# Optimization experiments

Hardware: AMD Instinct MI355X
Metric: run time of the kernel (lower is better)

The kernel has to match this reference:

```python
"""Hybrid diffusion backbone (parallel head groups) over latent tokens with an un-noised context prefix.

Each of DEPTH layers:
  adaLN-modulated RMSNorm -> one combined input projection whose columns are partitioned into
    A: 2-D neighbourhood attention heads (8 x 128; 8x16 clamped grid window plus all context keys
       in one softmax; learned per-head 2-D relative position bias)
    B: Fourier mixing channel groups (4 x 128; real part of the 2-D DFT over positions x group channels)
    C: Hyena order-2 channels (512; centred width-3 short conv gates, two-sided implicit long filters
       applied through rfft / irfft with zero padding to 2L)
  -> per-group RMSNorm, concatenation over groups, one output projection, adaLN gate, residual add;
  adaLN-modulated RMSNorm -> gated MLP with a centred depthwise conv before the activation -> gate, residual.
Context tokens share all layer weights, are modulated by c_ctx and read only context tokens.

Inputs:  x (BATCH, SEQ, D_MODEL), c (BATCH, D_MODEL), ctx (BATCH, CTX_LEN, D_MODEL), c_ctx (D_MODEL,),
         per-layer weights stacked on a leading DEPTH axis.
Output:  (BATCH, SEQ, D_MODEL) latent stream after the final RMSNorm.
"""
import math
import jax
import jax.numpy as jnp
from jax import lax
import numpy as np

D_MODEL = 2048
BATCH = 2
SEQ = 16384
DEPTH = 4

GRID_W = 64
CTX_LEN = 256
D_MIX = D_MODEL
HEAD_DIM = 128
NA_WIDTH = D_MIX // 2
NA_HEADS = NA_WIDTH // HEAD_DIM
NA_KH = 8
NA_KW = 16
FN_WIDTH = D_MIX // 4
FN_GROUPS = 4
FN_GROUP_DIM = FN_WIDTH // FN_GROUPS
HY_WIDTH = D_MIX - NA_WIDTH - FN_WIDTH
HY_ORDER = 2
HY_BANDS = 16
HY_EMB = 1 + 2 * HY_BANDS
HY_FILTER_HIDDEN = 64
HY_FAST_DECAY = 0.3
HY_SLOW_DECAY = 1.5
HY_TARGET = 1e-2
HY_MIN_DECAY = math.log(HY_TARGET) / HY_SLOW_DECAY
HY_MAX_DECAY = math.log(HY_TARGET) / HY_FAST_DECAY
CONV_W = 3
D_FF = 11 * D_MODEL // 4
D_IN = 3 * NA_WIDTH + FN_WIDTH + (HY_ORDER + 1) * HY_WIDTH
N_MOD = 6
EPS = 1e-6


def rmsnorm(x, g):
    xf = x.astype(jnp.float32)
    y = xf * lax.rsqrt(jnp.mean(xf * xf, axis=-1, keepdims=True) + EPS)
    return (y * g.astype(jnp.float32)).astype(x.dtype)


def modulate(h, shift, scale):
    return h * (1 + scale) + shift


def dwconv_centred(x, w, b):
    L = x.shape[1]
    pad = CONV_W // 2
    xp = jnp.pad(x, ((0, 0), (pad, pad), (0, 0)))
    return sum(xp[:, j:j + L] * w[j] for j in range(CONV_W)) + b


def heads(t):
    return t.reshape(*t.shape[:-1], NA_HEADS, HEAD_DIM)


def split_projection(p):
    o1, o2, o3 = NA_WIDTH, 2 * NA_WIDTH, 3 * NA_WIDTH
    o4 = o3 + FN_WIDTH
    return p[..., :o1], p[..., o1:o2], p[..., o2:o3], p[..., o3:o4], p[..., o4:]


def neighbourhood_attention(q, k, v, kc, vc, rpb):
    B, L, H, Dh = q.shape
    rows = L // GRID_W
    kh = min(NA_KH, rows)
    n_loc = kh * NA_KW
    scale = Dh ** -0.5
    col = np.arange(GRID_W)
    col_start = np.clip(col - NA_KW // 2, 0, GRID_W - NA_KW)
    col_idx = col_start[:, None] + np.arange(NA_KW)[None, :]
    dcol = col_idx - col[:, None] + (NA_KW - 1)
    rpb_cols = rpb[:, :, dcol]
    kg = k.reshape(B, rows, GRID_W, H, Dh)
    vg = v.reshape(B, rows, GRID_W, H, Dh)
    q_rows = q.reshape(B, rows, GRID_W, H, Dh).transpose(1, 0, 2, 3, 4)

    def row_block(args):
        r, q_r = args
        r0 = jnp.clip(r - kh // 2, 0, rows - kh)
        k_rows = lax.dynamic_slice_in_dim(kg, r0, kh, axis=1)
        v_rows = lax.dynamic_slice_in_dim(vg, r0, kh, axis=1)
        k_win = jnp.take(k_rows, col_idx, axis=2)
        v_win = jnp.take(v_rows, col_idx, axis=2)
        drow = r0 + jnp.arange(kh) - r + (NA_KH - 1)
        bias = jnp.take(rpb_cols, drow, axis=1).transpose(0, 2, 1, 3)
        s_loc = jnp.einsum("bqhd,biqjhd->bhqij", q_r, k_win).astype(jnp.float32) * scale
        s_loc = s_loc + bias.astype(jnp.float32)
        s_ctx = jnp.einsum("bqhd,bchd->bhqc", q_r, kc).astype(jnp.float32) * scale
        s = jnp.concatenate([s_loc.reshape(B, H, GRID_W, n_loc), s_ctx], axis=-1)
        p = jax.nn.softmax(s, axis=-1).astype(v.dtype)
        p_loc = p[..., :n_loc].reshape(B, H, GRID_W, kh, NA_KW)
        return (jnp.einsum("bhqij,biqjhd->bqhd", p_loc, v_win)
                + jnp.einsum("bhqc,bchd->bqhd", p[..., n_loc:], vc))

    out = lax.map(row_block, (jnp.arange(rows), q_rows))
    return out.transpose(1, 0, 2, 3, 4).reshape(B, L, H * Dh)


def context_attention(qc, kc, vc):
    B, Lc, H, Dh = qc.shape
    s = jnp.einsum("bqhd,bkhd->bhqk", qc, kc).astype(jnp.float32) * (Dh ** -0.5)
    p = jax.nn.softmax(s, axis=-1).astype(vc.dtype)
    return jnp.einsum("bhqk,bkhd->bqhd", p, vc).reshape(B, Lc, H * Dh)


def fourier_mix(f):
    B, L, _ = f.shape
    fg = f.astype(jnp.float32).reshape(B, L, FN_GROUPS, FN_GROUP_DIM)
    y = jnp.fft.fft2(fg, axes=(1, 3), norm="ortho").real
    return y.reshape(B, L, FN_WIDTH).astype(f.dtype)


def hyena_kernel_spectrum(L, w1, b1, w2, b2, w3, freq):
    pos = jnp.arange(L, dtype=jnp.float32)[:, None]
    t = pos / max(L - 1, 1)
    bands = jnp.linspace(1e-4, HY_BANDS - 1, HY_BANDS, dtype=jnp.float32)
    ang = bands * (2.0 * math.pi / L) * pos
    z = jnp.concatenate([t, jnp.cos(ang), -jnp.sin(ang)], axis=-1)
    hdn = jnp.sin(freq * (z @ w1 + b1))
    hdn = jnp.sin(freq * (hdn @ w2 + b2))
    h = (hdn @ w3).astype(jnp.float32).reshape(L, HY_ORDER, 2, HY_WIDTH)
    deltas = jnp.linspace(HY_MIN_DECAY, HY_MAX_DECAY, HY_WIDTH, dtype=jnp.float32)
    h = h * jnp.exp(-t * jnp.abs(deltas))[:, None, None, :]
    hf, hb = h[:, :, 0], h[:, :, 1]
    kernel = jnp.concatenate([hf, jnp.zeros_like(hf[:1]), hb[:0:-1]], axis=0)
    return jnp.fft.rfft(kernel, axis=0)


def long_conv(z, k_spec, bias):
    L = z.shape[1]
    zf = z.astype(jnp.float32)
    y = jnp.fft.irfft(jnp.fft.rfft(zf, n=2 * L, axis=1) * k_spec, n=2 * L, axis=1)[:, :L]
    return (y + zf * bias).astype(z.dtype)


def hyena_mix(u, conv_w, conv_b, k_spec, bias):
    u = dwconv_centred(u, conv_w, conv_b)
    v, x1, x2 = jnp.split(u, HY_ORDER + 1, axis=-1)
    z = x1 * long_conv(v, k_spec[:, 0], bias[0])
    return x2 * long_conv(z, k_spec[:, 1], bias[1])


def merge_groups(a, f, hy, g):
    o1, o2 = NA_WIDTH, NA_WIDTH + FN_WIDTH
    return jnp.concatenate([rmsnorm(a, g[:o1]), rmsnorm(f, g[o1:o2]), rmsnorm(hy, g[o2:])], axis=-1)


def conv_gated_mlp(h, w_up, conv_w, conv_b, w_down):
    gate, up = jnp.split(h @ w_up, 2, axis=-1)
    return (jax.nn.gelu(dwconv_centred(gate, conv_w, conv_b), approximate=True) * up) @ w_down


def setup_inputs(seed: int = 0) -> dict:
    key = jax.random.key(seed)
    ks = jax.random.split(key, 26)

    def nrm(k, shape, s):
        return s * jax.random.normal(k, shape, dtype=jnp.float32)

    def gain(k, shape):
        return 1.0 + 0.02 * jax.random.normal(k, shape, dtype=jnp.float32)

    return {
        "x": nrm(ks[0], (BATCH, SEQ, D_MODEL), 1.0),
        "c": nrm(ks[1], (BATCH, D_MODEL), 1.0),
        "ctx": nrm(ks[2], (BATCH, CTX_LEN, D_MODEL), 1.0),
        "c_ctx": nrm(ks[3], (D_MODEL,), 1.0),
        "ada_w": nrm(ks[4], (DEPTH, D_MODEL, N_MOD * D_MODEL), 0.3 * D_MODEL ** -0.5),
        "ada_b": nrm(ks[5], (DEPTH, N_MOD * D_MODEL), 0.02),
        "norm1_g": gain(ks[6], (DEPTH, D_MODEL)),
        "norm2_g": gain(ks[7], (DEPTH, D_MODEL)),
        "w_in": nrm(ks[8], (DEPTH, D_MODEL, D_IN), D_MODEL ** -0.5),
        "na_rpb": nrm(ks[9], (DEPTH, NA_HEADS, 2 * NA_KH - 1, 2 * NA_KW - 1), 0.02),
        "hy_conv_w": nrm(ks[10], (DEPTH, CONV_W, (HY_ORDER + 1) * HY_WIDTH), CONV_W ** -0.5),
        "hy_conv_b": nrm(ks[11], (DEPTH, (HY_ORDER + 1) * HY_WIDTH), 0.02),
        "hy_w1": nrm(ks[12], (DEPTH, HY_EMB, HY_FILTER_HIDDEN), HY_EMB ** -0.5),
        "hy_b1": nrm(ks[13], (DEPTH, HY_FILTER_HIDDEN), 0.02),
        "hy_w2": nrm(ks[14], (DEPTH, HY_FILTER_HIDDEN, HY_FILTER_HIDDEN), HY_FILTER_HIDDEN ** -0.5),
        "hy_b2": nrm(ks[15], (DEPTH, HY_FILTER_HIDDEN), 0.02),
        "hy_w3": nrm(ks[16], (DEPTH, HY_FILTER_HIDDEN, HY_ORDER * 2 * HY_WIDTH), HY_FILTER_HIDDEN ** -0.5),
        "hy_freq": gain(ks[17], (DEPTH, HY_FILTER_HIDDEN)),
        "hy_bias": nrm(ks[18], (DEPTH, HY_ORDER, HY_WIDTH), 0.1),
        "mix_norm_g": gain(ks[19], (DEPTH, D_MIX)),
        "w_out": nrm(ks[20], (DEPTH, D_MIX, D_MODEL), D_MIX ** -0.5),
        "ffn_w_up": nrm(ks[21], (DEPTH, D_MODEL, 2 * D_FF), D_MODEL ** -0.5),
        "ffn_conv_w": nrm(ks[22], (DEPTH, CONV_W, D_FF), CONV_W ** -0.5),
        "ffn_conv_b": nrm(ks[23], (DEPTH, D_FF), 0.02),
        "ffn_w_down": nrm(ks[24], (DEPTH, D_FF, D_MODEL), D_FF ** -0.5),
        "final_norm_g": gain(ks[25], (D_MODEL,)),
    }


def reference(x, c, ctx, c_ctx, ada_w, ada_b, norm1_g, norm2_g, w_in, na_rpb,
              hy_conv_w, hy_conv_b, hy_w1, hy_b1, hy_w2, hy_b2, hy_w3, hy_freq, hy_bias,
              mix_norm_g, w_out, ffn_w_up, ffn_conv_w, ffn_conv_b, ffn_w_down, final_norm_g):
    L = x.shape[1]
    Lc = ctx.shape[1]
    xc = ctx
    s_lat = jax.nn.silu(c)
    s_ctx = jax.nn.silu(c_ctx)
    for l in range(DEPTH):
        update_ctx = l < DEPTH - 1
        mod = (s_lat @ ada_w[l] + ada_b[l])[:, None, :]
        sh1, sc1, g1, sh2, sc2, g2 = jnp.split(mod, N_MOD, axis=-1)
        mod_c = s_ctx @ ada_w[l] + ada_b[l]
        csh1, csc1, cg1, csh2, csc2, cg2 = jnp.split(mod_c, N_MOD, axis=-1)
        filt = (hy_w1[l], hy_b1[l], hy_w2[l], hy_b2[l], hy_w3[l], hy_freq[l])

        h = modulate(rmsnorm(x, norm1_g[l]), sh1, sc1)
        hc = modulate(rmsnorm(xc, norm1_g[l]), csh1, csc1)
        q, k, v, f, hy = split_projection(h @ w_in[l])
        if update_ctx:
            qc, kc, vc, fc, hyc = split_projection(hc @ w_in[l])
        else:
            kc, vc = jnp.split(hc @ w_in[l][:, NA_WIDTH:3 * NA_WIDTH], 2, axis=-1)
        kc_h, vc_h = heads(kc), heads(vc)
        a = neighbourhood_attention(heads(q), heads(k), heads(v), kc_h, vc_h, na_rpb[l])
        y = merge_groups(a, fourier_mix(f),
                         hyena_mix(hy, hy_conv_w[l], hy_conv_b[l], hyena_kernel_spectrum(L, *filt), hy_bias[l]),
                         mix_norm_g[l])
        x = x + g1 * (y @ w_out[l])
        if update_ctx:
            ac = context_attention(heads(qc), kc_h, vc_h)
            yc = merge_groups(ac, fourier_mix(fc),
                              hyena_mix(hyc, hy_conv_w[l], hy_conv_b[l], hyena_kernel_spectrum(Lc, *filt), hy_bias[l]),
                              mix_norm_g[l])
            xc = xc + cg1 * (yc @ w_out[l])

        ffn = (ffn_w_up[l], ffn_conv_w[l], ffn_conv_b[l], ffn_w_down[l])
        x = x + g2 * conv_gated_mlp(modulate(rmsnorm(x, norm2_g[l]), sh2, sc2), *ffn)
        if update_ctx:
            xc = xc + cg2 * conv_gated_mlp(modulate(rmsnorm(xc, norm2_g[l]), csh2, csc2), *ffn)
    return rmsnorm(x, final_norm_g)
```

## Files before the change

kernel.hip:

```cpp
#include <hip/hip_runtime.h>
#include <cstdio>
#include <cstdint>
namespace pg8 {
#define PG8_LAS __attribute__((address_space(3)))
typedef unsigned short bf16_t;
typedef short bf16x8 __attribute__((ext_vector_type(8)));
typedef float f32x4 __attribute__((ext_vector_type(4)));
typedef unsigned u32x4 __attribute__((ext_vector_type(4)));
constexpr int BM = 256, BK = 64, HALF = 128, HTB = HALF * BK * 2  , STAGE_BYTES = 8 * HTB, NXCD = 8, WGM = 8;

__host__ __device__ __forceinline__ int lds_byte(int r, int c) { const int st = (r >> 4) * 2 + (c >> 5), rr = r & 15, cc = c & 31, ob = rr * 64 + cc * 2; return st * 1024 + (ob ^ (((ob >> 9) & 1) << 5)); }
__host__ __device__ __forceinline__ void stage_rc(int b, int& R, int& C) { const int st = b / 1024, sb = b % 1024, swz = sb ^ (((sb >> 9) & 1) << 5); R = (st >> 1) * 16 + swz / 64; C = (st & 1) * 32 + (swz % 64) / 2; }
__host__ __device__ __forceinline__ int perm32(int rho) { const int n = rho >> 4, i = rho & 15; return 8 * (i >> 2) + 4 * n + (i & 3); }

struct Unit { int pm, pn, type; };

__device__ __forceinline__ void map_unit(int w, int nwg, int nM, int nN, Unit& u) {
    { const int q = nwg / NXCD, r = nwg % NXCD, xcd = w % NXCD, off = w / NXCD; w = (xcd < r ? xcd * (q + 1) : r * (q + 1) + (xcd - r) * q) + off; }
    const int nig = WGM * nN, gid = w / nig, fm = gid * WGM, gsz = (nM - fm) < WGM ? (nM - fm) : WGM;
    u.pm = fm + ((w % nig) % gsz); u.pn = (w % nig) / gsz;
}
struct Sched2 {
    int n1, nM1, nN1, n2, nM2, nN2, G, c; const char *A1, *B1, *A2, *B2; size_t tstep;
    __device__ __forceinline__ bool next(int i, Unit& u) const {
        const long L = (long)i * G + c;
        if (L < n1) { map_unit((int)L, n1, nM1, nN1, u); u.type = 0; return true; }
        if (L < n1 + n2) { map_unit((int)L - n1, n2, nM2, nN2, u); u.type = 1; return true; }
        return false;
    }
    __device__ __forceinline__ const char* a_ptr(const Unit& u) const { return (u.type ? A2 : A1) + (size_t)u.pm * tstep; }
    __device__ __forceinline__ const char* b_ptr(const Unit& u) const { return (u.type ? B2 : B1) + (size_t)u.pn * tstep; }
    __device__ __forceinline__ void a_ready(const Unit&) const {}
    __device__ __forceinline__ void done(const Unit&) const {}
};

__device__ __forceinline__ unsigned cvt_pk_bf16(float lo, float hi) { unsigned r; asm volatile("v_cvt_pk_bf16_f32 %0, %1, %2" : "=v"(r) : "v"(lo), "v"(hi)); return r; }
typedef float f32x2 __attribute__((ext_vector_type(2)));

template <class Epi, class Sched, bool ALIGN_EPI = false, bool SP2 = false>
__device__ __forceinline__ void gemm_phase(PG8_LAS unsigned char* lds, const int Kdim, const Sched& S, const Epi& E) {
    int tid_ = threadIdx.x; asm volatile("" : "+v"(tid_));
    const int tid = tid_, wid = __builtin_amdgcn_readfirstlane(tid >> 6), lane = tid & 63, wr = wid >> 2, wc = wid & 3, fr = lane & 15, fq = lane >> 4;
    const int K = Kdim, nt = K / BK;
    unsigned voffA[2], voffB[2];
#pragma unroll
    for (int i = 0; i < 2; ++i) { int R, C; stage_rc(tid * 16 + i * 8192, R, C); const int Rb = Epi::PERM ? ((R & ~31) + perm32(R & 31)) : R;
        voffA[i] = (unsigned)(R * K + C) * 2u; voffB[i] = (unsigned)(Rb * K + C) * 2u; }
    const size_t kstep = (size_t)(BK * 2);
    const size_t hstep = (size_t)HALF * K * 2;
    const size_t tstep = 2 * hstep;
    const unsigned ldsw = (unsigned)wid * 1024u;
    const int aoff = lds_byte(wr * 64 + fr, fq * 8), boff = lds_byte(wc * 32 + fr, fq * 8);
#define PG8_SA(b, h) (((b) * 2 + (h)) * HTB)
#define PG8_SB(b, h) ((4 + (b) * 2 + (h)) * HTB)
#define PG8_STAGE(bufoff, gbase, voff) do { _Pragma("unroll") for (int _i = 0; _i < 2; ++_i) \
        __builtin_amdgcn_global_load_lds((const unsigned*)((const char*)(gbase) + (voff)[_i]), (PG8_LAS unsigned*)(lds + (bufoff) + ldsw + _i * 8192), 16, 0, 0); } while (0)
#define PG8_LDA(dst, b, h) do { _Pragma("unroll") for (int m = 0; m < 4; ++m) _Pragma("unroll") for (int k = 0; k < 2; ++k) dst[m][k] = *(const PG8_LAS bf16x8*)(lds + PG8_SA(b, h) + aoff + m * 2048 + k * 1024); } while (0)
#define PG8_LDB(dst, b, h) do { _Pragma("unroll") for (int n = 0; n < 2; ++n) _Pragma("unroll") for (int k = 0; k < 2; ++k) dst[n][k] = *(const PG8_LAS bf16x8*)(lds + PG8_SB(b, h) + boff + n * 2048 + k * 1024); } while (0)
// ... 116 lines not shown
constexpr size_t WS_HFC = 6 * MiB;
constexpr size_t WS_HF = 8 * MiB;
constexpr size_t WS_WIN = WS_HF + 128 * MiB;
constexpr size_t WS_WOUT = WS_WIN + 80 * MiB;
constexpr size_t WS_WUP = WS_WOUT + 32 * MiB;
constexpr size_t WS_WDN = WS_WUP + 176 * MiB;
constexpr size_t WS_H = WS_WDN + 88 * MiB;
constexpr size_t WS_QK = WS_H + 130 * MiB;
constexpr size_t WS_VT = WS_QK + 130 * MiB;
constexpr size_t WS_T32 = WS_VT + 65 * MiB;
constexpr size_t WS_A = WS_T32 + 260 * MiB;
constexpr size_t WS_HID = WS_QK;
constexpr size_t WS_EDGE = WS_A + 65 * MiB;
constexpr size_t EDGE_ELEMS = (size_t)NEDGE * DFF;
constexpr size_t WS_KS = WS_EDGE + 68 * MiB;
constexpr size_t WS_END = WS_KS + 64 * MiB;
static_assert((size_t)MT * DFF * 2 <= WS_EDGE - WS_QK, "hidden overlay");
static_assert(3 * EDGE_ELEMS * 4 <= 68 * MiB, "edge buffers");
static_assert((size_t)MT * DM * 2 == 130 * MiB && (size_t)1024 * MT * 2 == 65 * MiB && (size_t)2048 * MT * 4 == 260 * MiB, "sizes");
constexpr int CW_BAR = 4096;

constexpr int RING_BYTES = 131072;
constexpr int XTRA_OFF = RING_BYTES, XTRA_BYTES = 28672;
constexpr int MISC_OFF = XTRA_OFF + XTRA_BYTES;
constexpr int TW_OFF = XTRA_OFF + 24576;
constexpr int ATT_KC_OFF = 0, ATT_KC_PITCH = 272, ATT_VC_OFF = 256 * ATT_KC_PITCH, ATT_VC_PITCH = 528, ATT_BIAS_OFF = ATT_VC_OFF + 128 * ATT_VC_PITCH;
static_assert(ATT_BIAS_OFF + 8 * 465 * 4 <= TW_OFF, "attention LDS map");
constexpr int LDS_BYTES = MISC_OFF + 256;

#define GAS __attribute__((address_space(1)))
#define LAS __attribute__((address_space(3)))
// ... 134 lines not shown
            *(GAS f32x4*)(MOD + ((size_t)l * 3 + s) * (NMOD * DM) + j0 + 4 * cc) = t;
        }
        __syncthreads();
    }
}
__device__ __forceinline__ void transpose_item(const GAS float* W, int K, int N, GAS bf16* WT, int k0, int n0, int drow0, LAS float* scr, int lane) {
#pragma unroll 8
    for (int i = 0; i < 32; ++i) { const int kk = 2 * i + (lane >> 5); scr[kk * 33 + (lane & 31)] = W[(size_t)(k0 + kk) * N + n0 + (lane & 31)]; }
    LDS_WAIT(); asm volatile("" ::: "memory");
    const int c = lane & 7;
#pragma unroll
    for (int j = 0; j < 4; ++j) { const int n = (lane >> 3) + 8 * j; const LAS float* s = scr + (8 * c) * 33 + n;
        v4u o; o.x = pk2(s[0 * 33], s[1 * 33]); o.y = pk2(s[2 * 33], s[3 * 33]); o.z = pk2(s[4 * 33], s[5 * 33]); o.w = pk2(s[6 * 33], s[7 * 33]);
        *(GAS v4u*)(WT + (size_t)(drow0 + n) * K + k0 + 8 * c) = o; }
    LDS_WAIT(); asm volatile("" ::: "memory");
}
__device__ __forceinline__ void pa_weights(Frame& F) {
    const GAS float* p_win = IN(w_in); const GAS float* p_wout = IN(w_out); const GAS float* p_wup = IN(ffn_w_up); const GAS float* p_wdn = IN(ffn_w_down);
    {
        LAS float* wt = (LAS float*)F.lds;
        LAS float* tab = (LAS float*)(F.lds + 64 * 129 * 4);
        if (F.tid < 128) tab[F.tid] = cospif((float)F.tid * (1.0f / 64.0f));
        for (int item = F.vcu; item < DEPTH * 4 * 32; item += F.G) {
            const int l = item >> 7, g = (item >> 5) & 3, k0 = (item & 31) * 64;
            __syncthreads();
            for (int i = F.tid; i < 64 * 128; i += NTHR) { const int kk = i >> 7, cc = i & 127; wt[kk * 129 + cc] = p_win[((size_t)l * DM + k0 + kk) * DIN + 3072 + g * 128 + cc]; }
            __syncthreads();
            const int kk = F.tid & 63;
            GAS bf16* dst = WSP(bf16, WS_WIN) + ((size_t)l * DIN + 3072 + g * 128) * DM + k0 + kk;
            for (int i = 0; i < 16; ++i) {
// ... 16 lines not shown
        if (r < I_IN) { const int kb = r / 144; int nb = r % 144; if (nb >= 96) nb += 16;
            transpose_item(p_win + (size_t)l * DM * DIN, DM, DIN, WSP(bf16, WS_WIN) + (size_t)l * DIN * DM, kb * 64, nb * 32, nb * 32, scr, F.lane); continue; }
        r -= I_IN;
        if (r < I_OUT) { const int kb = r / 64, nb = r % 64;
            transpose_item(p_wout + (size_t)l * DM * DM, DM, DM, WSP(bf16, WS_WOUT) + (size_t)l * DM * DM, kb * 64, nb * 32, nb * 32, scr, F.lane); continue; }
        r -= I_OUT;
        if (r < I_UP) { const int kb = r / 352, nb = r % 352; const int n0 = nb * 32;
            const int drow = n0 < DFF ? (n0 >> 7) * 256 + (n0 & 127) : ((n0 - DFF) >> 7) * 256 + 128 + ((n0 - DFF) & 127);
            transpose_item(p_wup + (size_t)l * DM * 2 * DFF, DM, 2 * DFF, WSP(bf16, WS_WUP) + (size_t)l * 2 * DFF * DM, kb * 64, n0, drow, scr, F.lane); continue; }
        r -= I_UP;
        { const int kb = r / 64, nb = r % 64;
            transpose_item(p_wdn + (size_t)l * DFF * DM, DFF, DM, WSP(bf16, WS_WDN) + (size_t)l * DM * DFF, kb * 64, nb * 32, nb * 32, scr, F.lane); }
    }
}

__device__ __forceinline__ void norm_phase(Frame& F, int l, int which, bool with_ctx) {
    const GAS float* gain = (which ? IN(norm2_g) : IN(norm1_g)) + (size_t)l * DM;
    const GAS float* MOD = WSP(float, WS_MOD) + (size_t)l * 3 * (NMOD * DM);
    const bool first = (l == 0 && which == 0);
    const GAS float* xl = first ? IN(x) : F.out; const GAS float* xc = first ? IN(ctx) : WSP(float, WS_XC);
    GAS bf16* H = WSP(bf16, WS_H);
    const int gw = F.vcu * NWAVES + F.wave, NGW = F.G * NWAVES, nrows = with_ctx ? MT : ML;
    for (int row = gw; row < nrows; row += NGW) {
        const int s = row < SEQ ? 0 : row < ML ? 1 : 2;
        const GAS float* xr = row < ML ? xl + (size_t)row * DM : xc + (size_t)(row - ML) * DM;
        const GAS float* shp = MOD + (size_t)s * (NMOD * DM) + (which ? 3 : 0) * DM; const GAS float* scp = shp + DM;
        f32x4 v[8]; float ss = 0.f;
#pragma unroll
        for (int j = 0; j < 8; ++j) { v[j] = *(const GAS f32x4*)(xr + 4 * (F.lane + 64 * j)); ss += (v[j].x * v[j].x + v[j].y * v[j].y) + (v[j].z * v[j].z + v[j].w * v[j].w); }
        const float rstd = 1.0f / sqrtf(wave_sum(ss, F.lane) * (1.0f / DM) + EPS);
        GAS bf16* hr = H + (size_t)row * DM;
#pragma unroll
        for (int j = 0; j < 8; ++j) { const int k = 4 * (F.lane + 64 * j);
            const f32x4 g = *(const GAS f32x4*)(gain + k), sc = *(const GAS f32x4*)(scp + k), sh = *(const GAS f32x4*)(shp + k);
            const f32x4 y = (v[j] * rstd * g) * (1.0f + sc) + sh;
            v2u o; o.x = pk2(y.x, y.y); o.y = pk2(y.z, y.w); *(GAS v2u*)(hr + k) = o; }
    }
}
__device__ __forceinline__ void final_norm_phase(Frame& F) {
    const GAS float* p_g = IN(final_norm_g);
    const int gw = F.vcu * NWAVES + F.wave, NGW = F.G * NWAVES;
    for (int row = gw; row < ML; row += NGW) {
        GAS float* xr = F.out + (size_t)row * DM;
        f32x4 v[8]; float ss = 0.f;
// ... 109 lines not shown
        pg8::f32x4 gv[2][2];
#pragma unroll
        for (int bj = 0; bj < 2; ++bj)
#pragma unroll
            for (int n = 0; n < 2; ++n) gv[bj][n] = *(const GAS pg8::f32x4*)(gate + (size_t)s * (NMOD * DM) + col0 + bj * 128 + n * 16);
#pragma unroll
        for (int ai = 0; ai < 2; ++ai)
#pragma unroll
            for (int m = 0; m < 4; ++m) { const size_t off = (size_t)(ai * 128 + m * 16) * DM + col0;
#pragma unroll
                for (int bj = 0; bj < 2; ++bj)
#pragma unroll
                    for (int n = 0; n < 2; ++n) { const pg8::f32x4 b = *(const GAS pg8::f32x4*)(bs + off + bj * 128 + n * 16);
                        *(GAS pg8::f32x4*)(os + off + bj * 128 + n * 16) = b + gv[bj][n] * acc[ai][bj][m][n]; }
                asm volatile("" ::: "memory"); }
    }
};
struct EpiUp {
    static constexpr bool PERM = true, AFTER_DRAIN = false;
    GAS bf16* HID; GAS float* EG; GAS float* EP; GAS float* EU; const GAS float* cw; const GAS float* cb;
    __device__ __forceinline__ void operator()(pg8::f32x4 (&acc)[2][2][4][2], const pg8::Unit& u, int wr_, int wc_, int fr_, int fq_) const {
        int t_ = threadIdx.x; asm volatile("" : "+v"(t_));
        const int fr = t_ & 15, fq = (t_ >> 4) & 3, wc = (t_ >> 6) & 3, wr = t_ >> 8; (void)wr_; (void)wc_; (void)fr_; (void)fq_;
        const int lane = t_ & 63;
        const unsigned hc0 = (unsigned)(u.pn * 128 + wc * 32 + 8 * fq);
        const int src_prev = (lane & 48) | ((fr + 15) & 15), src_next = (lane & 48) | ((fr + 1) & 15);
        const bool e0 = fr == 0, e3 = fr == 15;
        __builtin_amdgcn_sched_barrier(0);
#pragma unroll
        for (int ai = 0; ai < 2; ++ai) {
// ... 257 lines not shown
    const f32x4 c = *(const GAS f32x4*)(p + n0); const float l = n0 > 0 ? p[n0 - 1] : 0.f, r = n0 + 4 < Lq ? p[n0 + 4] : 0.f;
    return (f32x4){w0 * l + w1 * c.x + w2 * c.y + bb, w0 * c.x + w1 * c.y + w2 * c.z + bb, w0 * c.y + w1 * c.z + w2 * c.w + bb, w0 * c.z + w1 * c.w + w2 * r + bb};
}
__device__ __forceinline__ void tw4(const LAS f32x2* TH, const LAS f32x2* TL, int n0, f32x2 (&w)[4]) {
    const f32x2 th = TH[n0 >> 7]; const LAS f32x4* tl = (const LAS f32x4*)(TL + (n0 & 127)); const f32x4 a = tl[0], b = tl[1];
    w[0] = cmul(th, (f32x2){a.x, a.y}); w[1] = cmul(th, (f32x2){a.z, a.w}); w[2] = cmul(th, (f32x2){b.x, b.y}); w[3] = cmul(th, (f32x2){b.z, b.w});
}

#define LT() ({ int lt_ = tid; asm volatile("" : "+v"(lt_)); lt_; })
__device__ __forceinline__ void hyena_latent(Frame& F, int l, int ch, LAS f32x2* X, const LAS f32x2* TH, const LAS f32x2* TL, GAS f32x2* KS) {
    GAS float* T32 = WSP(float, WS_T32);
    GAS float* hv = T32 + (size_t)(512 + ch) * MT; const GAS float* hx1 = T32 + (size_t)(1024 + ch) * MT; const GAS float* hx2 = T32 + (size_t)(1536 + ch) * MT;
    const GAS float* cw = IN(hy_conv_w) + (size_t)l * 3 * 1536; const GAS float* cb = IN(hy_conv_b) + (size_t)l * 1536;
    const GAS float* HF = WSP(float, WS_HF); const GAS float* p_hb = IN(hy_bias) + (size_t)l * 2 * HYW + ch;
    const int tid = F.tid;
    GAS f32x4* KS4 = (GAS f32x4*)KS; GAS f32x4* KE4 = KS4 + FFTN / 2;
    for (int o = 0; o < 2; ++o) {
        const GAS float* hf = HF + (size_t)(o * 1024 + ch) * SEQ; const GAS float* hbr = HF + (size_t)(o * 1024 + 512 + ch) * SEQ;
        const float bias = p_hb[o * HYW];
        const float vw0 = cw[ch], vw1 = cw[1536 + ch], vw2 = cw[3072 + ch], vbb = cb[ch];
        const GAS float* hx = o == 0 ? hx1 : hx2; const int xo = o == 0 ? 512 : 1024;
        const float xw0 = cw[xo + ch], xw1 = cw[1536 + xo + ch], xw2 = cw[3072 + xo + ch], xbb = cb[xo + ch];
        for (int par = 0; par < 2; ++par) {
#pragma unroll
            for (int i = 0; i < 8; ++i) { const int g = LT() + NTHR * i, n0 = 4 * g; const f32x4 f = *(const GAS f32x4*)(hf + n0), bk = *(const GAS f32x4*)(hbr + n0);
                LAS f32x4* XP = (LAS f32x4*)(X + phys(n0));
                if (par == 0) { XP[0] = (f32x4){f.x + bk.x, 0.f, f.y + bk.y, 0.f}; XP[1] = (f32x4){f.z + bk.z, 0.f, f.w + bk.w, 0.f}; }
                else { f32x2 w[4]; tw4(TH, TL, n0, w); const f32x4 d = f - bk;
                    XP[0] = (f32x4){w[0].x * d.x, w[0].y * d.x, w[1].x * d.y, w[1].y * d.y}; XP[1] = (f32x4){w[2].x * d.z, w[2].y * d.z, w[3].x * d.w, w[3].y * d.w}; } }
            __syncthreads();
            fft_fwd(X, TH, TL, tid);
#pragma unroll
            for (int i = 0; i < 8; ++i) { const int g = LT() + NTHR * i; const LAS f32x4* XP = (const LAS f32x4*)(X + phys(4 * g)); KS4[2 * g] = XP[0]; KS4[2 * g + 1] = XP[1]; }
            __syncthreads();
#pragma unroll 4
            for (int i = 0; i < 8; ++i) { const int g = LT() + NTHR * i, n0 = 4 * g;
                f32x4 z0, z1; if (o == 0) { z0 = conv3v(hv, n0, SEQ, vw0, vw1, vw2, vbb); z1 = conv3v(hv + SEQ, n0, SEQ, vw0, vw1, vw2, vbb); } else { z0 = *(const GAS f32x4*)(hv + n0); z1 = *(const GAS f32x4*)(hv + SEQ + n0); }
                LAS f32x4* XP = (LAS f32x4*)(X + phys(n0));
                if (par == 0) { XP[0] = (f32x4){z0.x, z1.x, z0.y, z1.y}; XP[1] = (f32x4){z0.z, z1.z, z0.w, z1.w}; }
                else { f32x2 w[4]; tw4(TH, TL, n0, w);
                    const f32x2 a0 = cmul((f32x2){z0.x, z1.x}, w[0]), a1 = cmul((f32x2){z0.y, z1.y}, w[1]), a2 = cmul((f32x2){z0.z, z1.z}, w[2]), a3 = cmul((f32x2){z0.w, z1.w}, w[3]);
                    XP[0] = (f32x4){a0.x, a0.y, a1.x, a1.y}; XP[1] = (f32x4){a2.x, a2.y, a3.x, a3.y}; } }
            __syncthreads();
            fft_fwd(X, TH, TL, tid);
#pragma unroll 4
            for (int i = 0; i < 8; ++i) { const int g = LT() + NTHR * i; LAS f32x4* XP = (LAS f32x4*)(X + phys(4 * g)); const f32x4 k0 = KS4[2 * g], k1 = KS4[2 * g + 1], u0 = XP[0], u1 = XP[1];
                const f32x2 a0 = cmul((f32x2){u0.x, u0.y}, (f32x2){k0.x, k0.y}), a1 = cmul((f32x2){u0.z, u0.w}, (f32x2){k0.z, k0.w}), a2 = cmul((f32x2){u1.x, u1.y}, (f32x2){k1.x, k1.y}), a3 = cmul((f32x2){u1.z, u1.w}, (f32x2){k1.z, k1.w});
                XP[0] = (f32x4){a0.x, a0.y, a1.x, a1.y}; XP[1] = (f32x4){a2.x, a2.y, a3.x, a3.y}; }
            __syncthreads();
            fft_inv(X, TH, TL, tid);
            if (par == 0) {
#pragma unroll
                for (int i = 0; i < 8; ++i) { const int g = LT() + NTHR * i; const LAS f32x4* XP = (const LAS f32x4*)(X + phys(4 * g)); KE4[2 * g] = XP[0]; KE4[2 * g + 1] = XP[1]; }
                __syncthreads();
            }
        }
#pragma unroll 4
        for (int i = 0; i < 8; ++i) { const int g = LT() + NTHR * i, n0 = 4 * g;
            f32x4 z0, z1; if (o == 0) { z0 = conv3v(hv, n0, SEQ, vw0, vw1, vw2, vbb); z1 = conv3v(hv + SEQ, n0, SEQ, vw0, vw1, vw2, vbb); } else { z0 = *(const GAS f32x4*)(hv + n0); z1 = *(const GAS f32x4*)(hv + SEQ + n0); }
            const f32x4 g0 = conv3v(hx, n0, SEQ, xw0, xw1, xw2, xbb), g1 = conv3v(hx + SEQ, n0, SEQ, xw0, xw1, xw2, xbb);
            const f32x4 e0 = KE4[2 * g], e1 = KE4[2 * g + 1];
            LAS f32x4* XP = (LAS f32x4*)(X + phys(n0)); const f32x4 u0 = XP[0], u1 = XP[1];
            f32x2 w[4]; tw4(TH, TL, n0, w);
// ... 154 lines not shown
    extern __shared__ __attribute__((aligned(16))) unsigned char lds[];
    Frame F;
    F.lds = (LAS unsigned char*)lds;
    F.tid = threadIdx.x; F.lane = F.tid & 63; F.wave = __builtin_amdgcn_readfirstlane(F.tid >> 6);
    F.G = gridDim.x; { const int bx = blockIdx.x; F.vcu = (F.G % 8 == 0) ? (bx % 8) * (F.G / 8) + bx / 8 : bx; }
    F.ws = args.ws; F.out = args.out;
    volatile LAS unsigned* MISC = (volatile LAS unsigned*)(F.lds + MISC_OFF);
    for (int u = F.tid; u < 64; u += NTHR) MISC[u] = 0u;
    __syncthreads();
    XcdBarrier bar = xcd_barrier_post((unsigned*)(F.ws + WS_CTL) + CW_BAR, MISC + 8);
    LAS unsigned char* ring = F.lds;
#define GRID_BAR() do { unsigned* bp_ = bar.bar; unsigned bx_ = bar.x; asm volatile("" : "+s"(bp_), "+s"(bx_)); XcdBarrier b_ = bar; b_.bar = bp_; b_.x = bx_; xcd_barrier(b_); } while (0)


#if !defined(OFF_PA)
    for (int rep = 0, nrep = opaque_int(REP_PA); rep < nrep; ++rep) { REFRESH(F); pa_adaln(F); __syncthreads(); pa_weights(F); __syncthreads(); }
#endif

    GRID_BAR();

    for (int l = 0; l < DEPTH; ++l) {
        const bool uc = l < DEPTH - 1;
        const int npm = uc ? PMT : PML;
        const GAS float* MODL = WSP(float, WS_MOD) + (size_t)l * 3 * (NMOD * DM);

#if !defined(OFF_P0)
        for (int rep = 0, nrep = opaque_int(REP_THIN); rep < nrep; ++rep) { REFRESH(F); norm_phase(F, l, 0, true); __syncthreads();
 REFRESH(F); filter_phase(F, l, uc); __syncthreads(); }
#endif

        GRID_BAR();
        {
            const char* Hb = (const char*)WSP(bf16, WS_H); const char* Wb = (const char*)(WSP(bf16, WS_WIN) + (size_t)l * DIN * DM);
            pg8::Sched2 S; S.n1 = PMT * 8; S.nM1 = PMT; S.nN1 = 8; S.n2 = 12 * PMT; S.nM2 = 12; S.nN2 = PMT; S.G = F.G; S.c = (int)blockIdx.x;
            S.A1 = Hb; S.B1 = Wb; S.A2 = Wb + (size_t)2048 * DM * 2; S.B2 = Hb; S.tstep = (size_t)256 * DM * 2;
            EpiIn E{WSP(bf16, WS_QK), WSP(bf16, WS_VT), WSP(float, WS_T32)};

#if !defined(OFF_P1)
            for (int rep = 0, nrep = opaque_int(REP_P1); rep < nrep; ++rep) { pg8::gemm_phase<EpiIn, pg8::Sched2, true, true>(ring, DM, S, E); __syncthreads(); }
#endif

        }
        GRID_BAR();

#if !defined(OFF_ATT)
        for (int rep = 0, nrep = opaque_int(REP_ATT); rep < nrep; ++rep) { REFRESH(F); attn_phase(F, l, uc); }
#endif
#if !defined(OFF_FFT)
        REFRESH(F); fft_phase(F, l, uc);
#endif

        GRID_BAR();

#if !defined(OFF_P3)
        for (int rep = 0, nrep = opaque_int(REP_THIN); rep < nrep; ++rep) { REFRESH(F); merge_phase(F, l, uc); __syncthreads(); }
#endif

        GRID_BAR();
        {
            pg8::Sched2 S; S.n1 = npm * 8; S.nM1 = npm; S.nN1 = 8; S.n2 = 0; S.nM2 = 1; S.nN2 = 1; S.G = F.G; S.c = (int)blockIdx.x;
            S.A1 = (const char*)WSP(bf16, WS_H); S.B1 = (const char*)(WSP(bf16, WS_WOUT) + (size_t)l * DM * DM); S.A2 = S.A1; S.B2 = S.B1; S.tstep = (size_t)256 * DM * 2;
            EpiRes E{l == 0 ? IN(x) : F.out, l == 0 ? IN(ctx) : WSP(float, WS_XC), F.out, WSP(float, WS_XC), MODL + 2 * DM};

#if !defined(OFF_P4)
            pg8::gemm_phase<EpiRes, pg8::Sched2, true, true>(ring, DM, S, E);
#endif

        }
        GRID_BAR();

#if !defined(OFF_P5)
        for (int rep = 0, nrep = opaque_int(REP_THIN); rep < nrep; ++rep) { REFRESH(F); norm_phase(F, l, 1, uc); }
#endif

        GRID_BAR();
        {
            pg8::Sched2 S; S.n1 = npm * 44; S.nM1 = npm; S.nN1 = 44; S.n2 = 0; S.nM2 = 1; S.nN2 = 1; S.G = F.G; S.c = (int)blockIdx.x;
            S.A1 = (const char*)WSP(bf16, WS_H); S.B1 = (const char*)(WSP(bf16, WS_WUP) + (size_t)l * 2 * DFF * DM); S.A2 = S.A1; S.B2 = S.B1; S.tstep = (size_t)256 * DM * 2;
            GAS float* EG = WSP(float, WS_EDGE);
            EpiUp E{WSP(bf16, WS_HID), EG, EG + EDGE_ELEMS, EG + 2 * EDGE_ELEMS, IN(ffn_conv_w) + (size_t)l * 3 * DFF, IN(ffn_conv_b) + (size_t)l * DFF};

#if !defined(OFF_P6)
            for (int rep = 0, nrep = opaque_int(REP_P6); rep < nrep; ++rep) { pg8::gemm_phase<EpiUp, pg8::Sched2, true, true>(ring, DM, S, E); __syncthreads(); }
#endif

        }
        GRID_BAR();

#if !defined(OFF_P6B)
        for (int rep = 0, nrep = opaque_int(REP_THIN); rep < nrep; ++rep) { REFRESH(F); edge_fix_phase(F, l, uc); }
#endif

        GRID_BAR();
        {
            pg8::Sched2 S; S.n1 = npm * 8; S.nM1 = npm; S.nN1 = 8; S.n2 = 0; S.nM2 = 1; S.nN2 = 1; S.G = F.G; S.c = (int)blockIdx.x;
            S.A1 = (const char*)WSP(bf16, WS_HID); S.B1 = (const char*)(WSP(bf16, WS_WDN) + (size_t)l * DM * DFF); S.A2 = S.A1; S.B2 = S.B1; S.tstep = (size_t)256 * DFF * 2;
            EpiRes E{F.out, WSP(float, WS_XC), F.out, WSP(float, WS_XC), MODL + 5 * DM};

#if !defined(OFF_P7)
            pg8::gemm_phase<EpiRes, pg8::Sched2, true, true>(ring, DFF, S, E);
#endif

        }
        GRID_BAR();
    }
    REFRESH(F); final_norm_phase(F);
}

extern "C" void kernel_launch(void* const* d_in, const int* in_sizes, int n_in, void* d_out, int out_size, void* d_ws, size_t ws_size, hipStream_t stream) {
    static int grid = 0;
    if (grid == 0) {
        if (n_in != 26 || in_sizes[0] != ML * DM || out_size != ML * DM || ws_size < WS_END) { fprintf(stderr, "kernel_launch: unexpected shapes (n_in %d, in0 %d, out %d, ws %zu < %zu)\n", n_in, n_in > 0 ? in_sizes[0] : -1, out_size, ws_size, (size_t)WS_END); grid = -1; return; }
        int dev = 0, cus = 0, per_cu = 0;
        if (hipGetDevice(&dev) != hipSuccess || hipDeviceGetAttribute(&cus, hipDeviceAttributeMultiprocessorCount, dev) != hipSuccess) { grid = -1; return; }
        if (hipFuncSetAttribute((const void*)fwd_kernel, hipFuncAttributeMaxDynamicSharedMemorySize, LDS_BYTES) != hipSuccess) { fprintf(stderr, "kernel_launch: hipFuncSetAttribute failed\n"); grid = -1; return; }
        if (hipOccupancyMaxActiveBlocksPerMultiprocessor(&per_cu, (const void*)fwd_kernel, NTHR, LDS_BYTES) != hipSuccess || per_cu < 1) { fprintf(stderr, "kernel_launch: occupancy query reports %d\n", per_cu); }
        (void)hipGetLastError();
// ... 10 lines not shown
```

Before: 17.94 ms.

## Split-K the context-row output and down projections into slabs reduced in norm phase

The context-token tiles of the output projection and FFN down projection are no longer scheduled as ordinary M tiles. They run as a separate split-K pass over four K slices, each writing gated partial sums to a slab buffer. The following norm phase sums the slabs into the context residual, and a context copy is added to the prologue. This aims to shorten the tail of the few context tiles, at the cost of extra slab traffic. The Hyena filter loop also keeps part of the kernel spectrum in registers instead of re-reading global memory, with adjusted unrolling.

```diff
diff --git a/kernel.hip b/kernel.hip
--- a/kernel.hip
+++ b/kernel.hip
@@ -34,14 +34,26 @@
     __device__ __forceinline__ void done(const Unit&) const {}
 };
 
+struct SchedK {
+    int nsub, nN, ksplit, pm0, G, c; const char *A, *B; size_t tstep, kbytes;
+    __device__ __forceinline__ bool next(int i, Unit& u) const {
+        const long L = (long)i * G + c; if (L >= nsub) return false;
+        const int j = (int)L / ksplit; u.type = (int)L % ksplit; u.pm = pm0 + j / nN; u.pn = j % nN; return true;
+    }
+    __device__ __forceinline__ const char* a_ptr(const Unit& u) const { return A + (size_t)u.pm * tstep + (size_t)u.type * kbytes; }
+    __device__ __forceinline__ const char* b_ptr(const Unit& u) const { return B + (size_t)u.pn * tstep + (size_t)u.type * kbytes; }
+    __device__ __forceinline__ void a_ready(const Unit&) const {}
+    __device__ __forceinline__ void done(const Unit&) const {}
+};
+
 __device__ __forceinline__ unsigned cvt_pk_bf16(float lo, float hi) { unsigned r; asm volatile("v_cvt_pk_bf16_f32 %0, %1, %2" : "=v"(r) : "v"(lo), "v"(hi)); return r; }
 typedef float f32x2 __attribute__((ext_vector_type(2)));
 
 template <class Epi, class Sched, bool ALIGN_EPI = false, bool SP2 = false>
-__device__ __forceinline__ void gemm_phase(PG8_LAS unsigned char* lds, const int Kdim, const Sched& S, const Epi& E) {
+__device__ __forceinline__ void gemm_phase(PG8_LAS unsigned char* lds, const int Kdim  , const int Klen  , const Sched& S, const Epi& E) {
     int tid_ = threadIdx.x; asm volatile("" : "+v"(tid_));
     const int tid = tid_, wid = __builtin_amdgcn_readfirstlane(tid >> 6), lane = tid & 63, wr = wid >> 2, wc = wid & 3, fr = lane & 15, fq = lane >> 4;
-    const int K = Kdim, nt = K / BK;
+    const int K = Kdim, nt = Klen / BK;
     unsigned voffA[2], voffB[2];
 #pragma unroll
     for (int i = 0; i < 2; ++i) { int R, C; stage_rc(tid * 16 + i * 8192, R, C); const int Rb = Epi::PERM ? ((R & ~31) + perm32(R & 31)) : R;
@@ -188,7 +200,8 @@
 constexpr size_t WS_EDGE = WS_A + 65 * MiB;
 constexpr size_t EDGE_ELEMS = (size_t)NEDGE * DFF;
 constexpr size_t WS_KS = WS_EDGE + 68 * MiB;
-constexpr size_t WS_END = WS_KS + 64 * MiB;
+constexpr size_t WS_SLAB = WS_KS + 64 * MiB;
+constexpr size_t WS_END = WS_SLAB + 16 * MiB;
 static_assert((size_t)MT * DFF * 2 <= WS_EDGE - WS_QK, "hidden overlay");
 static_assert(3 * EDGE_ELEMS * 4 <= 68 * MiB, "edge buffers");
 static_assert((size_t)MT * DM * 2 == 130 * MiB && (size_t)1024 * MT * 2 == 65 * MiB && (size_t)2048 * MT * 4 == 260 * MiB, "sizes");
@@ -353,6 +366,10 @@
         v4u o; o.x = pk2(s[0 * 33], s[1 * 33]); o.y = pk2(s[2 * 33], s[3 * 33]); o.z = pk2(s[4 * 33], s[5 * 33]); o.w = pk2(s[6 * 33], s[7 * 33]);
         *(GAS v4u*)(WT + (size_t)(drow0 + n) * K + k0 + 8 * c) = o; }
     LDS_WAIT(); asm volatile("" ::: "memory");
+}
+__device__ __forceinline__ void pa_ctx_copy(Frame& F) {
+    const GAS f32x4* src = (const GAS f32x4*)IN(ctx); GAS f32x4* dst = WSP(f32x4, WS_XC);
+    for (int i = F.vcu * NTHR + F.tid; i < MC * DM / 4; i += F.G * NTHR) dst[i] = src[i];
 }
 __device__ __forceinline__ void pa_weights(Frame& F) {
     const GAS float* p_win = IN(w_in); const GAS float* p_wout = IN(w_out); const GAS float* p_wup = IN(ffn_w_up); const GAS float* p_wdn = IN(ffn_w_down);
@@ -399,7 +416,7 @@
     }
 }
 
-__device__ __forceinline__ void norm_phase(Frame& F, int l, int which, bool with_ctx) {
+__device__ __forceinline__ void norm_phase(Frame& F, int l, int which, bool with_ctx, int nslab) {
     const GAS float* gain = (which ? IN(norm2_g) : IN(norm1_g)) + (size_t)l * DM;
     const GAS float* MOD = WSP(float, WS_MOD) + (size_t)l * 3 * (NMOD * DM);
     const bool first = (l == 0 && which == 0);
@@ -412,7 +429,17 @@
         const GAS float* shp = MOD + (size_t)s * (NMOD * DM) + (which ? 3 : 0) * DM; const GAS float* scp = shp + DM;
         f32x4 v[8]; float ss = 0.f;
 #pragma unroll
-        for (int j = 0; j < 8; ++j) { v[j] = *(const GAS f32x4*)(xr + 4 * (F.lane + 64 * j)); ss += (v[j].x * v[j].x + v[j].y * v[j].y) + (v[j].z * v[j].z + v[j].w * v[j].w); }
+        for (int j = 0; j < 8; ++j) v[j] = *(const GAS f32x4*)(xr + 4 * (F.lane + 64 * j));
+        if (row >= ML && nslab > 0) {
+            const GAS float* sl = WSP(float, WS_SLAB) + (size_t)(row - ML) * DM; GAS float* xw = WSP(float, WS_XC) + (size_t)(row - ML) * DM;
+            for (int ks = 0; ks < nslab; ++ks)
+#pragma unroll
+                for (int j = 0; j < 8; ++j) v[j] += *(const GAS f32x4*)(sl + (size_t)ks * MC * DM + 4 * (F.lane + 64 * j));
+#pragma unroll
+            for (int j = 0; j < 8; ++j) *(GAS f32x4*)(xw + 4 * (F.lane + 64 * j)) = v[j];
+        }
+#pragma unroll
+        for (int j = 0; j < 8; ++j) ss += (v[j].x * v[j].x + v[j].y * v[j].y) + (v[j].z * v[j].z + v[j].w * v[j].w);
         const float rstd = 1.0f / sqrtf(wave_sum(ss, F.lane) * (1.0f / DM) + EPS);
         GAS bf16* hr = H + (size_t)row * DM;
 #pragma unroll
@@ -552,6 +579,29 @@
                     for (int n = 0; n < 2; ++n) { const pg8::f32x4 b = *(const GAS pg8::f32x4*)(bs + off + bj * 128 + n * 16);
                         *(GAS pg8::f32x4*)(os + off + bj * 128 + n * 16) = b + gv[bj][n] * acc[ai][bj][m][n]; }
                 asm volatile("" ::: "memory"); }
+    }
+};
+struct EpiSlab {
+    static constexpr bool PERM = false, AFTER_DRAIN = false;
+    GAS float* slab; const GAS float* gate;
+    __device__ __forceinline__ void operator()(pg8::f32x4 (&acc)[2][2][4][2], const pg8::Unit& u, int wr_, int wc_, int fr_, int fq_) const {
+        int t_ = threadIdx.x; asm volatile("" : "+v"(t_));
+        const int fr = t_ & 15, fq = (t_ >> 4) & 3, wc = (t_ >> 6) & 3, wr = t_ >> 8; (void)wr_; (void)wc_; (void)fr_; (void)fq_;
+        const int row0 = u.pm * 256 + wr * 64 + fr - ML, col0 = u.pn * 256 + wc * 32 + 4 * fq;
+        pg8::f32x4 gv[2][2];
+#pragma unroll
+        for (int bj = 0; bj < 2; ++bj)
+#pragma unroll
+            for (int n = 0; n < 2; ++n) gv[bj][n] = *(const GAS pg8::f32x4*)(gate + (size_t)2 * (NMOD * DM) + col0 + bj * 128 + n * 16);
+        GAS float* sb = slab + (size_t)u.type * MC * DM;
+#pragma unroll
+        for (int ai = 0; ai < 2; ++ai)
+#pragma unroll
+            for (int m = 0; m < 4; ++m) { GAS float* os = sb + (size_t)(row0 + ai * 128 + m * 16) * DM + col0;
+#pragma unroll
+                for (int bj = 0; bj < 2; ++bj)
+#pragma unroll
+                    for (int n = 0; n < 2; ++n) *(GAS pg8::f32x4*)(os + bj * 128 + n * 16) = gv[bj][n] * acc[ai][bj][m][n]; }
     }
 };
 struct EpiUp {
@@ -839,7 +889,9 @@
     const GAS float* cw = IN(hy_conv_w) + (size_t)l * 3 * 1536; const GAS float* cb = IN(hy_conv_b) + (size_t)l * 1536;
     const GAS float* HF = WSP(float, WS_HF); const GAS float* p_hb = IN(hy_bias) + (size_t)l * 2 * HYW + ch;
     const int tid = F.tid;
+    constexpr int KR = 6;
     GAS f32x4* KS4 = (GAS f32x4*)KS; GAS f32x4* KE4 = KS4 + FFTN / 2;
+    f32x4 kreg[2 * KR];
     for (int o = 0; o < 2; ++o) {
         const GAS float* hf = HF + (size_t)(o * 1024 + ch) * SEQ; const GAS float* hbr = HF + (size_t)(o * 1024 + 512 + ch) * SEQ;
         const float bias = p_hb[o * HYW];
@@ -856,9 +908,9 @@
             __syncthreads();
             fft_fwd(X, TH, TL, tid);
 #pragma unroll
-            for (int i = 0; i < 8; ++i) { const int g = LT() + NTHR * i; const LAS f32x4* XP = (const LAS f32x4*)(X + phys(4 * g)); KS4[2 * g] = XP[0]; KS4[2 * g + 1] = XP[1]; }
+            for (int i = 0; i < 8; ++i) { const int g = LT() + NTHR * i; const LAS f32x4* XP = (const LAS f32x4*)(X + phys(4 * g)); if (i < KR) { kreg[2 * i] = XP[0]; kreg[2 * i + 1] = XP[1]; } else { KS4[2 * g] = XP[0]; KS4[2 * g + 1] = XP[1]; } }
             __syncthreads();
-#pragma unroll 4
+#pragma unroll 2
             for (int i = 0; i < 8; ++i) { const int g = LT() + NTHR * i, n0 = 4 * g;
                 f32x4 z0, z1; if (o == 0) { z0 = conv3v(hv, n0, SEQ, vw0, vw1, vw2, vbb); z1 = conv3v(hv + SEQ, n0, SEQ, vw0, vw1, vw2, vbb); } else { z0 = *(const GAS f32x4*)(hv + n0); z1 = *(const GAS f32x4*)(hv + SEQ + n0); }
                 LAS f32x4* XP = (LAS f32x4*)(X + phys(n0));
@@ -867,11 +919,17 @@
                     const f32x2 a0 = cmul((f32x2){z0.x, z1.x}, w[0]), a1 = cmul((f32x2){z0.y, z1.y}, w[1]), a2 = cmul((f32x2){z0.z, z1.z}, w[2]), a3 = cmul((f32x2){z0.w, z1.w}, w[3]);
                     XP[0] = (f32x4){a0.x, a0.y, a1.x, a1.y}; XP[1] = (f32x4){a2.x, a2.y, a3.x, a3.y}; } }
             __syncthreads();
+#if defined(PROBE_FFTCORE)
+            fft_fwd(X, TH, TL, tid); fft_inv(X, TH, TL, tid);
+            for (int i = 0; i < 8; ++i) { const int g = LT() + NTHR * i; LAS f32x4* XP = (LAS f32x4*)(X + phys(4 * g)); XP[0] = XP[0] * (1.0f / 16384.0f); XP[1] = XP[1] * (1.0f / 16384.0f); }
+            __syncthreads();
+#endif
             fft_fwd(X, TH, TL, tid);
-#pragma unroll 4
-            for (int i = 0; i < 8; ++i) { const int g = LT() + NTHR * i; LAS f32x4* XP = (LAS f32x4*)(X + phys(4 * g)); const f32x4 k0 = KS4[2 * g], k1 = KS4[2 * g + 1], u0 = XP[0], u1 = XP[1];
+#pragma unroll
+            for (int i = 0; i < 8; ++i) { const int g = LT() + NTHR * i; LAS f32x4* XP = (LAS f32x4*)(X + phys(4 * g)); f32x4 k0, k1; if (i < KR) { k0 = kreg[2 * i]; k1 = kreg[2 * i + 1]; } else { k0 = KS4[2 * g]; k1 = KS4[2 * g + 1]; } const f32x4 u0 = XP[0], u1 = XP[1];
                 const f32x2 a0 = cmul((f32x2){u0.x, u0.y}, (f32x2){k0.x, k0.y}), a1 = cmul((f32x2){u0.z, u0.w}, (f32x2){k0.z, k0.w}), a2 = cmul((f32x2){u1.x, u1.y}, (f32x2){k1.x, k1.y}), a3 = cmul((f32x2){u1.z, u1.w}, (f32x2){k1.z, k1.w});
-                XP[0] = (f32x4){a0.x, a0.y, a1.x, a1.y}; XP[1] = (f32x4){a2.x, a2.y, a3.x, a3.y}; }
+                XP[0] = (f32x4){a0.x, a0.y, a1.x, a1.y}; XP[1] = (f32x4){a2.x, a2.y, a3.x, a3.y};
+                if (i & 1) asm volatile("" ::: "memory"); }
             __syncthreads();
             fft_inv(X, TH, TL, tid);
             if (par == 0) {
@@ -1056,7 +1114,7 @@
 
 
 #if !defined(OFF_PA)
-    for (int rep = 0, nrep = opaque_int(REP_PA); rep < nrep; ++rep) { REFRESH(F); pa_adaln(F); __syncthreads(); pa_weights(F); __syncthreads(); }
+    for (int rep = 0, nrep = opaque_int(REP_PA); rep < nrep; ++rep) { REFRESH(F); pa_adaln(F); __syncthreads(); pa_weights(F); __syncthreads(); pa_ctx_copy(F); }
 #endif
 
     GRID_BAR();
@@ -1067,7 +1125,7 @@
         const GAS float* MODL = WSP(float, WS_MOD) + (size_t)l * 3 * (NMOD * DM);
 
 #if !defined(OFF_P0)
-        for (int rep = 0, nrep = opaque_int(REP_THIN); rep < nrep; ++rep) { REFRESH(F); norm_phase(F, l, 0, true); __syncthreads();
+        for (int rep = 0, nrep = opaque_int(REP_THIN); rep < nrep; ++rep) { REFRESH(F); norm_phase(F, l, 0, true, l > 0 ? 4 : 0); __syncthreads();
  REFRESH(F); filter_phase(F, l, uc); __syncthreads(); }
 #endif
 
@@ -1079,7 +1137,7 @@
             EpiIn E{WSP(bf16, WS_QK), WSP(bf16, WS_VT), WSP(float, WS_T32)};
 
 #if !defined(OFF_P1)
-            for (int rep = 0, nrep = opaque_int(REP_P1); rep < nrep; ++rep) { pg8::gemm_phase<EpiIn, pg8::Sched2, true, true>(ring, DM, S, E); __syncthreads(); }
+            for (int rep = 0, nrep = opaque_int(REP_P1); rep < nrep; ++rep) { pg8::gemm_phase<EpiIn, pg8::Sched2, true, true>(ring, DM, DM, S, E); __syncthreads(); }
 #endif
 
         }
@@ -1100,19 +1158,25 @@
 
         GRID_BAR();
         {
-            pg8::Sched2 S; S.n1 = npm * 8; S.nM1 = npm; S.nN1 = 8; S.n2 = 0; S.nM2 = 1; S.nN2 = 1; S.G = F.G; S.c = (int)blockIdx.x;
+            pg8::Sched2 S; S.n1 = PML * 8; S.nM1 = PML; S.nN1 = 8; S.n2 = 0; S.nM2 = 1; S.nN2 = 1; S.G = F.G; S.c = (int)blockIdx.x;
             S.A1 = (const char*)WSP(bf16, WS_H); S.B1 = (const char*)(WSP(bf16, WS_WOUT) + (size_t)l * DM * DM); S.A2 = S.A1; S.B2 = S.B1; S.tstep = (size_t)256 * DM * 2;
-            EpiRes E{l == 0 ? IN(x) : F.out, l == 0 ? IN(ctx) : WSP(float, WS_XC), F.out, WSP(float, WS_XC), MODL + 2 * DM};
-
+            EpiRes E{l == 0 ? IN(x) : F.out, WSP(float, WS_XC), F.out, WSP(float, WS_XC), MODL + 2 * DM};
 #if !defined(OFF_P4)
-            pg8::gemm_phase<EpiRes, pg8::Sched2, true, true>(ring, DM, S, E);
-#endif
-
+            pg8::gemm_phase<EpiRes, pg8::Sched2, true, true>(ring, DM, DM, S, E);
+#endif
+            if (uc) {
+                __syncthreads();
+                pg8::SchedK SK; SK.nsub = 16 * 4; SK.nN = 8; SK.ksplit = 4; SK.pm0 = PML; SK.G = F.G; SK.c = (int)blockIdx.x; SK.A = S.A1; SK.B = S.B1; SK.tstep = S.tstep; SK.kbytes = 512 * 2;
+                EpiSlab EA{WSP(float, WS_SLAB), MODL + 2 * DM};
+#if !defined(OFF_P4)
+                pg8::gemm_phase<EpiSlab, pg8::SchedK, true, true>(ring, DM, 512, SK, EA);
+#endif
+            }
         }
         GRID_BAR();
 
 #if !defined(OFF_P5)
-        for (int rep = 0, nrep = opaque_int(REP_THIN); rep < nrep; ++rep) { REFRESH(F); norm_phase(F, l, 1, uc); }
+        for (int rep = 0, nrep = opaque_int(REP_THIN); rep < nrep; ++rep) { REFRESH(F); norm_phase(F, l, 1, uc, 4); }
 #endif
 
         GRID_BAR();
@@ -1123,7 +1187,7 @@
             EpiUp E{WSP(bf16, WS_HID), EG, EG + EDGE_ELEMS, EG + 2 * EDGE_ELEMS, IN(ffn_conv_w) + (size_t)l * 3 * DFF, IN(ffn_conv_b) + (size_t)l * DFF};
 
 #if !defined(OFF_P6)
-            for (int rep = 0, nrep = opaque_int(REP_P6); rep < nrep; ++rep) { pg8::gemm_phase<EpiUp, pg8::Sched2, true, true>(ring, DM, S, E); __syncthreads(); }
+            for (int rep = 0, nrep = opaque_int(REP_P6); rep < nrep; ++rep) { pg8::gemm_phase<EpiUp, pg8::Sched2, true, true>(ring, DM, DM, S, E); __syncthreads(); }
 #endif
 
         }
@@ -1135,14 +1199,20 @@
 
         GRID_BAR();
         {
-            pg8::Sched2 S; S.n1 = npm * 8; S.nM1 = npm; S.nN1 = 8; S.n2 = 0; S.nM2 = 1; S.nN2 = 1; S.G = F.G; S.c = (int)blockIdx.x;
+            pg8::Sched2 S; S.n1 = PML * 8; S.nM1 = PML; S.nN1 = 8; S.n2 = 0; S.nM2 = 1; S.nN2 = 1; S.G = F.G; S.c = (int)blockIdx.x;
             S.A1 = (const char*)WSP(bf16, WS_HID); S.B1 = (const char*)(WSP(bf16, WS_WDN) + (size_t)l * DM * DFF); S.A2 = S.A1; S.B2 = S.B1; S.tstep = (size_t)256 * DFF * 2;
             EpiRes E{F.out, WSP(float, WS_XC), F.out, WSP(float, WS_XC), MODL + 5 * DM};
-
 #if !defined(OFF_P7)
-            pg8::gemm_phase<EpiRes, pg8::Sched2, true, true>(ring, DFF, S, E);
-#endif
-
+            pg8::gemm_phase<EpiRes, pg8::Sched2, true, true>(ring, DFF, DFF, S, E);
+#endif
+            if (uc) {
+                __syncthreads();
+                pg8::SchedK SK; SK.nsub = 16 * 4; SK.nN = 8; SK.ksplit = 4; SK.pm0 = PML; SK.G = F.G; SK.c = (int)blockIdx.x; SK.A = S.A1; SK.B = S.B1; SK.tstep = S.tstep; SK.kbytes = 1408 * 2;
+                EpiSlab EA{WSP(float, WS_SLAB), MODL + 5 * DM};
+#if !defined(OFF_P7)
+                pg8::gemm_phase<EpiSlab, pg8::SchedK, true, true>(ring, DFF, 1408, SK, EA);
+#endif
+            }
         }
         GRID_BAR();
     }
```

Result: faster. 17.47 ms (-2.6%).
